# Kernel tuning notes

Measured on AMD Instinct MI355X. Metric: run time of the kernel, lower is better.

## Reference

```python
import math
import jax, jax.numpy as jnp
from jax import lax

D_MODEL = 2048
BATCH = 4
SEQ = 4096
DEPTH = 4

CHUNK = 64
Q_BLOCK = 128
N_MIXERS = 4
EPS = 1e-6
NEG_INF = -1e30

A_WIDTH = D_MODEL
A_HEADS = 16
A_HEAD_DIM = A_WIDTH // (2 * A_HEADS)
T5_BUCKETS = 32
T5_MAX_DIST = 128

B_HEADS = 4
B_DK = D_MODEL // 2 // B_HEADS
B_DV = D_MODEL // B_HEADS
B_GATE_RANK = 16
B_GATE_TAU = 16.0

C_WIDTH = D_MODEL
C_BLOCKS = 8
C_BLOCK_DIM = C_WIDTH // C_BLOCKS
C_CONV = 4
C_C = 8.0

D_HEADS = 16
D_Q_RANK = 512
D_KV_RANK = 512
D_NOPE = 128
D_ROPE = 64
D_V = 128
ROPE_THETA = 10000.0


def _n_layers_of(m):
    return (DEPTH - m + N_MIXERS - 1) // N_MIXERS


N_A = _n_layers_of(0)
N_B = _n_layers_of(1)
N_C = _n_layers_of(2)
N_D = _n_layers_of(3)


def _rmsnorm(x, g):
    xf = x.astype(jnp.float32)
    y = xf * lax.rsqrt(jnp.mean(xf * xf, axis=-1, keepdims=True) + EPS)
    return (y * g.astype(jnp.float32)).astype(x.dtype)


def _chunk_mask(qpos, kpos):
    return (kpos[None, :] // CHUNK) <= (qpos[:, None] // CHUNK)


def _t5_bucket(rel):
    nb = T5_BUCKETS // 2
    max_exact = nb // 2
    ret = jnp.where(rel > 0, nb, 0)
    n = jnp.abs(rel)
    nf = jnp.maximum(n, 1).astype(jnp.float32)
    large = max_exact + (jnp.log(nf / max_exact) / math.log(T5_MAX_DIST / max_exact)
                         * (nb - max_exact)).astype(jnp.int32)
    large = jnp.minimum(large, nb - 1)
    return ret + jnp.where(n < max_exact, n, large)


def _rope(x, pos):
    half = x.shape[-1] // 2
    inv = ROPE_THETA ** (-jnp.arange(half, dtype=jnp.float32) / half)
    ang = pos[:, None] * inv[None, :]
    cos = jnp.cos(ang)[None, :, None, :]
    sin = jnp.sin(ang)[None, :, None, :]
    xf = x.astype(jnp.float32)
    x1, x2 = xf[..., :half], xf[..., half:]
    return jnp.concatenate([x1 * cos - x2 * sin, x2 * cos + x1 * sin], axis=-1).astype(x.dtype)


def _diff_attention(h, w_in, qk_g, lam_vecs, subln_g, w_out, rel_bias, layer_idx):
    B, S, _ = h.shape
    H, d = A_HEADS, A_HEAD_DIM
    q, k, v, g = jnp.split(h @ w_in, 4, axis=-1)
    q = _rmsnorm(q.reshape(B, S, H, 2, d), qk_g[0]) * (d ** -0.5)
    k = _rmsnorm(k.reshape(B, S, H, 2, d), qk_g[1])
    v = v.reshape(B, S, H, 2 * d)
    lf = lam_vecs.astype(jnp.float32)
    lam_init = 0.8 - 0.6 * math.exp(-0.3 * layer_idx)
    lam = jnp.exp(jnp.sum(lf[0] * lf[1])) - jnp.exp(jnp.sum(lf[2] * lf[3])) + lam_init
    kpos = jnp.arange(S)
    nq = S // Q_BLOCK
    qb = q.reshape(B, nq, Q_BLOCK, H, 2, d).transpose(1, 0, 2, 3, 4, 5)

    def block(args):
        qblk, j = args
        qpos = j * Q_BLOCK + jnp.arange(Q_BLOCK)
        bias = rel_bias[_t5_bucket(kpos[None, :] - qpos[:, None])]
        s = (jnp.einsum('bqhtd,bkhtd->bthqk', qblk, k).astype(jnp.float32)
             + jnp.transpose(bias, (2, 0, 1)).astype(jnp.float32))
        s = jnp.where(_chunk_mask(qpos, kpos), s, NEG_INF)
        p = jax.nn.softmax(s, axis=-1)
        attn = p[:, 0] - lam * p[:, 1]
        return jnp.einsum('bhqk,bkhe->bqhe', attn.astype(v.dtype), v)

    o = lax.map(block, (qb, jnp.arange(nq)))
    o = o.transpose(1, 0, 2, 3, 4).reshape(B, S, H, 2 * d)
    o = _rmsnorm(o, subln_g) * (1.0 - lam_init)
    y = o.reshape(B, S, A_WIDTH) * jax.nn.silu(g)
    return y @ w_out


def _gla(h, w_in, w_gate, gate_bias, out_g, w_out):
    B, S, _ = h.shape
    H, dk, dv = B_HEADS, B_DK, B_DV
    nc = S // CHUNK
    q, k, v, g, lr = jnp.split(
        h @ w_in, [H * dk, 2 * H * dk, 2 * H * dk + H * dv, 2 * H * dk + 2 * H * dv], axis=-1)
    log_alpha = jax.nn.log_sigmoid((lr @ w_gate + gate_bias).astype(jnp.float32)) / B_GATE_TAU

    def chunks(t, e):
        return t.astype(jnp.float32).reshape(B, nc, CHUNK, H, e).transpose(1, 0, 2, 3, 4)

    qc = chunks(q, dk) * (dk ** -0.5)
    kc = chunks(k, dk)
    vc = chunks(v, dv)
    cum = jnp.cumsum(chunks(log_alpha, dk), axis=2)
    total = cum[:, :, -1]
    kc = kc * jnp.exp(total[:, :, None] - cum)

    def step(state, xs):
        qi, ki, vi, ti = xs
        state = jnp.exp(ti)[..., None] * state + jnp.einsum('bchk,bchv->bhkv', ki, vi)
        return state, jnp.einsum('bchk,bhkv->bchv', qi, state)

    s0 = jnp.zeros((B, H, dk, dv), jnp.float32)
    _, o = lax.scan(step, s0, (qc, kc, vc, total))
    o = o.transpose(1, 0, 2, 3, 4).reshape(B, S, H, dv)
    o = _rmsnorm(o, out_g).reshape(B, S, H * dv).astype(h.dtype)
    return (o * jax.nn.silu(g)) @ w_out


def _rglru(h, w_in, conv_w, conv_b, w_rg, b_rg, w_ig, b_ig, lam, w_out):
    B, S, _ = h.shape
    u, g = jnp.split(h @ w_in, 2, axis=-1)
    up = jnp.pad(u, ((0, 0), (C_CONV - 1, 0), (0, 0)))
    xc = conv_b + up[:, 0:S] * conv_w[0]
    for t in range(1, C_CONV):
        xc = xc + up[:, t:t + S] * conv_w[t]
    xb = xc.reshape(B, S, C_BLOCKS, C_BLOCK_DIM)
    r = jax.nn.sigmoid((jnp.einsum('bsnd,nde->bsne', xb, w_rg).reshape(B, S, C_WIDTH)
                        + b_rg).astype(jnp.float32))
    i = jax.nn.sigmoid((jnp.einsum('bsnd,nde->bsne', xb, w_ig).reshape(B, S, C_WIDTH)
                        + b_ig).astype(jnp.float32))
    log_a = -C_C * r * jax.nn.softplus(-lam.astype(jnp.float32))
    a = jnp.exp(log_a)
    xin = jnp.sqrt(-jnp.expm1(2.0 * log_a)) * (i * xc.astype(jnp.float32))

    def combine(left, right):
        a_l, b_l = left
        a_r, b_r = right
        return a_l * a_r, a_r * b_l + b_r

    _, hs = lax.associative_scan(combine, (a, xin), axis=1)
    y = hs.astype(h.dtype) * jax.nn.silu(g)
    return y @ w_out


def _chunk_causal_attention(q, k, v):
    B, S, H, dq = q.shape
    dv = v.shape[-1]
    nq = S // Q_BLOCK
    kpos = jnp.arange(S)
    qb = q.reshape(B, nq, Q_BLOCK, H, dq).transpose(1, 0, 2, 3, 4)

    def block(args):
        qblk, j = args
        qpos = j * Q_BLOCK + jnp.arange(Q_BLOCK)
        s = jnp.einsum('bqhd,bkhd->bhqk', qblk, k).astype(jnp.float32)
        s = jnp.where(_chunk_mask(qpos, kpos), s, NEG_INF)
        p = jax.nn.softmax(s, axis=-1)
        return jnp.einsum('bhqk,bkhe->bqhe', p.astype(v.dtype), v)

    o = lax.map(block, (qb, jnp.arange(nq)))
    return o.transpose(1, 0, 2, 3, 4).reshape(B, S, H, dv)


def _mla(h, w_in, q_lat_g, kv_lat_g, w_uq, w_ukv, qk_g, w_out):
    B, S, _ = h.shape
    H = D_HEADS
    dqk = D_NOPE + D_ROPE
    cq, ckv, k_pe, g = jnp.split(
        h @ w_in, [D_Q_RANK, D_Q_RANK + D_KV_RANK, D_Q_RANK + D_KV_RANK + D_ROPE], axis=-1)
    q = (_rmsnorm(cq, q_lat_g) @ w_uq).reshape(B, S, H, dqk)
    kv = (_rmsnorm(ckv, kv_lat_g) @ w_ukv).reshape(B, S, H, D_NOPE + D_V)
    k_nope, v = kv[..., :D_NOPE], kv[..., D_NOPE:]
    pos = jnp.arange(S, dtype=jnp.float32)
    q_nope = _rmsnorm(q[..., :D_NOPE], qk_g[0, :D_NOPE])
    q_pe = _rope(_rmsnorm(q[..., D_NOPE:], qk_g[0, D_NOPE:]), pos)
    k_nope = _rmsnorm(k_nope, qk_g[1, :D_NOPE])
    k_pe = _rope(_rmsnorm(k_pe, qk_g[1, D_NOPE:])[:, :, None, :], pos)
    q = jnp.concatenate([q_nope, q_pe], axis=-1) * (dqk ** -0.5)
    k = jnp.concatenate([k_nope, jnp.broadcast_to(k_pe, (B, S, H, D_ROPE))], axis=-1)
    o = _chunk_causal_attention(q, k, v)
    y = o.reshape(B, S, H * D_V) * jax.nn.silu(g)
    return y @ w_out


def setup_inputs(seed: int = 0) -> dict:
    key = jax.random.key(seed)
    ks = jax.random.split(key, 29)
    f32 = jnp.float32

    def nrm(k, shape, scale):
        return jax.random.normal(k, shape, f32) * scale

    def gain(k, shape):
        return 1.0 + 0.02 * jax.random.normal(k, shape, f32)

    a_in = 4 * A_WIDTH
    b_in = 2 * B_HEADS * B_DK + 2 * B_HEADS * B_DV + B_GATE_RANK
    c_in = 2 * C_WIDTH
    d_in = D_Q_RANK + D_KV_RANK + D_ROPE + D_HEADS * D_V
    u = jax.random.uniform(ks[20], (N_C, C_WIDTH), f32, minval=0.9, maxval=0.999)
    a0 = u ** (1.0 / C_C)
    c_lambda = jnp.log(a0) - jnp.log1p(-a0)
    return {
        "x": nrm(ks[0], (BATCH, SEQ, D_MODEL), 1.0),
        "norm_g": gain(ks[1], (DEPTH, D_MODEL)),
        "rel_bias": nrm(ks[2], (T5_BUCKETS, A_HEADS), 0.2),
        "a_w_in": nrm(ks[3], (N_A, D_MODEL, a_in), D_MODEL ** -0.5),
        "a_qk_g": gain(ks[4], (N_A, 2, A_HEAD_DIM)),
        "a_lambda": nrm(ks[5], (N_A, 4, A_HEAD_DIM), 0.1),
        "a_subln_g": gain(ks[6], (N_A, 2 * A_HEAD_DIM)),
        "a_w_out": nrm(ks[7], (N_A, A_WIDTH, D_MODEL), A_WIDTH ** -0.5),
        "b_w_in": nrm(ks[8], (N_B, D_MODEL, b_in), D_MODEL ** -0.5),
        "b_w_gate": nrm(ks[9], (N_B, B_GATE_RANK, B_HEADS * B_DK), B_GATE_RANK ** -0.5),
        "b_gate_bias": nrm(ks[10], (N_B, B_HEADS * B_DK), 0.1),
        "b_out_g": gain(ks[11], (N_B, B_DV)),
        "b_w_out": nrm(ks[12], (N_B, B_HEADS * B_DV, D_MODEL), (B_HEADS * B_DV) ** -0.5),
        "c_w_in": nrm(ks[13], (N_C, D_MODEL, c_in), D_MODEL ** -0.5),
        "c_conv_w": nrm(ks[14], (N_C, C_CONV, C_WIDTH), C_CONV ** -0.5),
        "c_conv_b": nrm(ks[15], (N_C, C_WIDTH), 0.02),
        "c_w_rgate": nrm(ks[16], (N_C, C_BLOCKS, C_BLOCK_DIM, C_BLOCK_DIM), C_BLOCK_DIM ** -0.5),
        "c_b_rgate": nrm(ks[17], (N_C, C_WIDTH), 0.02),
        "c_w_igate": nrm(ks[18], (N_C, C_BLOCKS, C_BLOCK_DIM, C_BLOCK_DIM), C_BLOCK_DIM ** -0.5),
        "c_b_igate": nrm(ks[19], (N_C, C_WIDTH), 0.02),
        "c_lambda": c_lambda,
        "c_w_out": nrm(ks[21], (N_C, C_WIDTH, D_MODEL), C_WIDTH ** -0.5),
        "d_w_in": nrm(ks[22], (N_D, D_MODEL, d_in), D_MODEL ** -0.5),
        "d_q_lat_g": gain(ks[23], (N_D, D_Q_RANK)),
        "d_kv_lat_g": gain(ks[24], (N_D, D_KV_RANK)),
        "d_w_uq": nrm(ks[25], (N_D, D_Q_RANK, D_HEADS * (D_NOPE + D_ROPE)), D_Q_RANK ** -0.5),
        "d_w_ukv": nrm(ks[26], (N_D, D_KV_RANK, D_HEADS * (D_NOPE + D_V)), D_KV_RANK ** -0.5),
        "d_qk_g": gain(ks[27], (N_D, 2, D_NOPE + D_ROPE)),
        "d_w_out": nrm(ks[28], (N_D, D_HEADS * D_V, D_MODEL), (D_HEADS * D_V) ** -0.5),
    }


def reference(x, norm_g, rel_bias,
              a_w_in, a_qk_g, a_lambda, a_subln_g, a_w_out,
              b_w_in, b_w_gate, b_gate_bias, b_out_g, b_w_out,
              c_w_in, c_conv_w, c_conv_b, c_w_rgate, c_b_rgate, c_w_igate, c_b_igate,
              c_lambda, c_w_out,
              d_w_in, d_q_lat_g, d_kv_lat_g, d_w_uq, d_w_ukv, d_qk_g, d_w_out):
    for i in range(DEPTH):
        m, j = i % N_MIXERS, i // N_MIXERS
        h = _rmsnorm(x, norm_g[i])
        if m == 0:
            y = _diff_attention(h, a_w_in[j], a_qk_g[j], a_lambda[j], a_subln_g[j],
# ... rest of the reference not shown
```

## Files before the change

kernel.hip:

```cpp
#include <hip/hip_runtime.h>
#include <hip/hip_cooperative_groups.h>
#include <cstdio>
#include <cstring>
namespace cg = cooperative_groups;

#define DI __device__ __forceinline__
#define LAS __attribute__((address_space(3)))
typedef unsigned short bf16_t;
typedef short bf16x8 __attribute__((ext_vector_type(8)));
typedef short s16x4 __attribute__((ext_vector_type(4)));
typedef float f32x2 __attribute__((ext_vector_type(2)));
typedef float f32x4 __attribute__((ext_vector_type(4)));
typedef float f32x16 __attribute__((ext_vector_type(16)));
typedef unsigned u32x2 __attribute__((ext_vector_type(2)));
typedef unsigned u32x4 __attribute__((ext_vector_type(4)));
typedef __bf16 bf16v2_t __attribute__((ext_vector_type(2)));

constexpr int MTOK = 16384, DM = 2048, SEQ = 4096;
constexpr float EPS = 1e-6f, LOG2E = 1.4426950408889634f;
constexpr size_t MiB = (size_t)1 << 20;
constexpr size_t W_A_IN = 0, W_A_OUT = 32 * MiB, W_B_IN = 40 * MiB, W_B_OUT = 65 * MiB, W_C_IN = 73 * MiB, W_C_GATE = 89 * MiB,
                 W_C_OUT = 91 * MiB, W_D_IN = 99 * MiB, W_D_UQKV = 112 * MiB, W_D_OUT = 119 * MiB, HBUF = 127 * MiB, ACT = 191 * MiB,
                 WS_END = 511 * MiB;
constexpr size_t LAT = 0;
// ... 125 lines not shown
            PG8_BAR; PG8_WAIT_L(0); PG8_MMA(0, 1, At, B1); PG8_BAR;
            PG8_LDA(At, 1, 1); PG8_STAGE(PG8_SA(1, 0), a3, voffA);
            PG8_BAR; PG8_WAIT_L(0); PG8_MMA(1, 0, At, B0); PG8_BAR; PG8_SCHED;
            PG8_STAGE(PG8_SB(1, 1), b3 + hstepB, voffB);
            PG8_WAIT_V(6); PG8_BAR; PG8_MMA(1, 1, At, B1); PG8_BAR;
        }
        E(acc, cur, wr, wc, fr, fq, pre);
        if (!has_next) break;
#pragma unroll
        for (int a = 0; a < 2; ++a)
#pragma unroll
            for (int b = 0; b < 2; ++b)
#pragma unroll
                for (int m = 0; m < 4; ++m)
#pragma unroll
                    for (int n = 0; n < 2; ++n) acc[a][b][m][n] = (f32x4){0.f, 0.f, 0.f, 0.f};
        cur = nxt; cA = nA; cB = nB; ++ui; E.prefetch(cur, wr, fr, pre);
    }
    PG8_WAIT_V(0);
    if (wr == 0) PG8_BAR;
    PG8_BAR;
#undef PG8_SA
#undef PG8_SB
#undef PG8_STAGE
#undef PG8_LDA
#undef PG8_LDB
#undef PG8_MMA
#undef PG8_WAIT_V
#undef PG8_WAIT_L
#undef PG8_BAR
#undef PG8_SCHED
}

typedef f32x4 Acc[2][2][4][2];
struct EpiStore {
    bf16_t* O; int ldc; const float* ssq;
    DI void prefetch(const Unit& u, int wr, int fr, float (&pre)[8]) const {
#pragma unroll
        for (int i = 0; i < 8; ++i) pre[i] = ssq ? ssq[u.pm * BM + wr * 64 + fr + (i >> 2) * HALF + (i & 3) * 16] : 0.f; }
    DI void operator()(const Acc& acc, const Unit& u, int wr, int wc, int fr, int fq, const float (&pre)[8]) const {
        const int row0 = u.pm * BM + wr * 64 + fr, col0 = u.pn * BM + wc * 32 + 8 * fq;
#pragma unroll
        for (int ai = 0; ai < 2; ++ai)
#pragma unroll
            for (int m = 0; m < 4; ++m) { bf16_t* rowp = O + (size_t)(row0 + ai * HALF + m * 16) * ldc + col0;
                const float rs = ssq ? rsqrtf(pre[ai * 4 + m] * (1.f / DM) + EPS) : 1.f;
#pragma unroll
                for (int bj = 0; bj < 2; ++bj) { const f32x4 v0 = acc[ai][bj][m][0] * rs, v1 = acc[ai][bj][m][1] * rs;
                    u32x4 w; w.x = pk2(v0[0], v0[1]); w.y = pk2(v0[2], v0[3]); w.z = pk2(v1[0], v1[1]); w.w = pk2(v1[2], v1[3]);
                    *(u32x4*)(rowp + bj * HALF) = w; } }
    }
};
struct EpiStoreA {
    bf16_t* O; const float* qkg;
    DI void prefetch(const Unit&, int, int, float (&pre)[8]) const {
#pragma unroll
        for (int i = 0; i < 8; ++i) pre[i] = 0.f; }
    DI void operator()(const Acc& acc, const Unit& u, int wr, int wc, int fr, int fq, const float (&pre)[8]) const {
        const int row0 = u.pm * BM + wr * 64 + fr, col0 = u.pn * BM + wc * 64 + 8 * fq;
        const bool nrm = u.pn < 16;
        f32x4 gn[2][2];
        if (nrm) { const float* gp = qkg + (u.pn < 8 ? 0 : 64) + 8 * fq; const float gs = u.pn < 8 ? 0.125f * LOG2E : 1.f;
#pragma unroll
            for (int bj = 0; bj < 2; ++bj) { gn[bj][0] = *(const f32x4*)(gp + 32 * bj) * gs; gn[bj][1] = *(const f32x4*)(gp + 32 * bj + 4) * gs; } }
#pragma unroll
        for (int ai = 0; ai < 2; ++ai)
#pragma unroll
            for (int m = 0; m < 4; ++m) { bf16_t* rowp = O + (size_t)(row0 + ai * HALF + m * 16) * 8192 + col0;
                f32x4 v[2][2];
#pragma unroll
                for (int bj = 0; bj < 2; ++bj) { v[bj][0] = acc[ai][bj][m][0]; v[bj][1] = acc[ai][bj][m][1]; }
                if (nrm) { float ss = 0.f;
#pragma unroll
                    for (int bj = 0; bj < 2; ++bj)
#pragma unroll
                        for (int n = 0; n < 2; ++n) ss += v[bj][n][0] * v[bj][n][0] + v[bj][n][1] * v[bj][n][1] + v[bj][n][2] * v[bj][n][2] + v[bj][n][3] * v[bj][n][3];
                    ss += __shfl_xor(ss, 16); ss += __shfl_xor(ss, 32);
                    const float sc = rsqrtf(ss * (1.f / 64.f) + EPS);
#pragma unroll
                    for (int bj = 0; bj < 2; ++bj) { v[bj][0] = v[bj][0] * sc * gn[bj][0]; v[bj][1] = v[bj][1] * sc * gn[bj][1]; } }
#pragma unroll
                for (int bj = 0; bj < 2; ++bj) { u32x4 w; w.x = pk2(v[bj][0][0], v[bj][0][1]); w.y = pk2(v[bj][0][2], v[bj][0][3]); w.z = pk2(v[bj][1][0], v[bj][1][1]); w.w = pk2(v[bj][1][2], v[bj][1][3]);
                    *(u32x4*)(rowp + 32 * bj) = w; } }
    }
};
struct EpiStoreD {
    bf16_t* lat; bf16_t* g; const float* ssq; float* ssql;
    DI void prefetch(const Unit& u, int wr, int fr, float (&pre)[8]) const {
#pragma unroll
        for (int i = 0; i < 8; ++i) pre[i] = ssq[u.pm * BM + wr * 64 + fr + (i >> 2) * HALF + (i & 3) * 16]; }
    DI void operator()(const Acc& acc, const Unit& u, int wr, int wc, int fr, int fq, const float (&pre)[8]) const {
        const int row0 = u.pm * BM + wr * 64 + fr, col0 = u.pn * BM + wc * 32 + 8 * fq;
#pragma unroll
        for (int ai = 0; ai < 2; ++ai)
#pragma unroll
            for (int m = 0; m < 4; ++m) { const size_t row = (size_t)(row0 + ai * HALF + m * 16);
                const float rs = rsqrtf(pre[ai * 4 + m] * (1.f / DM) + EPS); float ss = 0.f;
#pragma unroll
                for (int bj = 0; bj < 2; ++bj) { const f32x4 v0 = acc[ai][bj][m][0] * rs, v1 = acc[ai][bj][m][1] * rs;
                    ss += v0[0] * v0[0] + v0[1] * v0[1] + v0[2] * v0[2] + v0[3] * v0[3] + v1[0] * v1[0] + v1[1] * v1[1] + v1[2] * v1[2] + v1[3] * v1[3];
                    u32x4 w; w.x = pk2(v0[0], v0[1]); w.y = pk2(v0[2], v0[3]); w.z = pk2(v1[0], v1[1]); w.w = pk2(v1[2], v1[3]);
                    const int col = col0 + bj * HALF;
                    if (col < 1088) *(u32x4*)(lat + row * 1088 + col) = w;
                    else if (col < 3136) *(u32x4*)(g + row * 2048 + (col - 1088)) = w; }
                if (u.pn < 4) { ss += __shfl_xor(ss, 16); ss += __shfl_xor(ss, 32); if (fq == 0) atomicAdd(ssql + (u.pn >> 1) * MTOK + row, ss); } }
    }
};
struct EpiStoreU {
    bf16_t* O; const float* ssql;
    DI void prefetch(const Unit& u, int wr, int fr, float (&pre)[8]) const {
        const float* sq = ssql + (u.pn >= 12 ? MTOK : 0);
#pragma unroll
        for (int i = 0; i < 8; ++i) pre[i] = sq[u.pm * BM + wr * 64 + fr + (i >> 2) * HALF + (i & 3) * 16]; }
    DI void operator()(const Acc& acc, const Unit& u, int wr, int wc, int fr, int fq, const float (&pre)[8]) const {
        const int row0 = u.pm * BM + wr * 64 + fr, col0 = u.pn * BM + wc * 32 + 8 * fq;
        const float* sq = ssql + (u.pn >= 12 ? MTOK : 0);
#pragma unroll
        for (int ai = 0; ai < 2; ++ai)
#pragma unroll
            for (int m = 0; m < 4; ++m) { bf16_t* rowp = O + (size_t)(row0 + ai * HALF + m * 16) * 7168 + col0;
                const float rs = rsqrtf(pre[ai * 4 + m] * (1.f / 512.f) + EPS);
#pragma unroll
                for (int bj = 0; bj < 2; ++bj) { const f32x4 v0 = acc[ai][bj][m][0] * rs, v1 = acc[ai][bj][m][1] * rs;
                    u32x4 w; w.x = pk2(v0[0], v0[1]); w.y = pk2(v0[2], v0[3]); w.z = pk2(v1[0], v1[1]); w.w = pk2(v1[2], v1[3]);
// ... 33 lines not shown
    DI void operator()(const Acc& acc, const Unit& u, int wr, int wc, int fr, int fq, const float (&pre)[8]) const {
        const int row0 = u.pm * BM + wr * 64 + fr, f0 = (u.pn >> 1) * 256 + (u.pn & 1) * 128 + wc * 32 + 8 * fq;
#pragma unroll
        for (int n = 0; n < 2; ++n) {
            const f32x4 br = *(const f32x4*)(brg + f0 + 4 * n), bi = *(const f32x4*)(big + f0 + 4 * n), sp = *(const f32x4*)(sp8t + f0 + 4 * n);
#pragma unroll
            for (int ai = 0; ai < 2; ++ai)
#pragma unroll
                for (int m = 0; m < 4; ++m) { const size_t o = (size_t)(row0 + ai * HALF + m * 16) * DM + f0 + 4 * n;
                    const u32x2 xw = *(const u32x2*)(xc + o);
                    const float xv[4] = {__uint_as_float(xw.x << 16), __uint_as_float(xw.x & 0xffff0000u), __uint_as_float(xw.y << 16), __uint_as_float(xw.y & 0xffff0000u)};
                    u32x4 w;
#pragma unroll
                    for (int e = 0; e < 4; ++e) { const float r = sigm(acc[ai][0][m][n][e] + br[e]), ig = sigm(acc[ai][1][m][n][e] + bi[e]);
                        const float la = -sp[e] * r, uu = -2.f * la;
                        const float om = uu * (1.f - uu * 0.5f * (1.f - uu * (1.f / 3.f) * (1.f - uu * 0.25f * (1.f - uu * 0.2f * (1.f - uu * (1.f / 6.f))))));
                        w[e] = pk2(la, sqrtf(fmaxf(om, 0.f)) * ig * xv[e]); }
                    *(u32x4*)(ax + o) = w; __builtin_amdgcn_sched_barrier(0); }
        }
    }
};
}

template <int MODE, class Epi>
DI void run_gemm(LAS unsigned char* lds, const bf16_t* A, const bf16_t* Bt, int N, int K, int lda, const Epi& E) {
    asm volatile("" : "+s"(K));
    pg8::Sched<MODE> S; S.init(MTOK, N, (int)gridDim.x, (int)blockIdx.x, lda, K);
    pg8::gemm_phase(lds, A, Bt, K, lda, S, E);
    __syncthreads();
}

DI void phase_convert(const Params& p, LAS unsigned char* lds) {
    LAS float* sm = (LAS float*)lds;
    const int tid = otid();
    for (int t = blockIdx.x; t < p.ntiles; t += gridDim.x) {
        int j = 0; while (j + 1 < p.njobs && p.jobs[j + 1].tile0 <= t) ++j;
        const float* src = p.jobs[j].src; bf16_t* dst = p.jobs[j].dst; const int K = p.jobs[j].K, N = p.jobs[j].N, ldw = p.jobs[j].ldw, ntn = p.jobs[j].ntn;
        const int tt = t - p.jobs[j].tile0, tn = tt % ntn, tk = tt / ntn, n0 = tn * 64, k0 = tk * 256;
        { const int n4 = (tid & 15) * 4, kr = tid >> 4; f32x4 v[8];
#pragma unroll
          for (int i = 0; i < 8; ++i) v[i] = (n0 + n4 < N) ? __builtin_nontemporal_load((const f32x4*)(src + (size_t)(k0 + kr + 32 * i) * ldw + n0 + n4)) : (f32x4){0.f, 0.f, 0.f, 0.f};
#pragma unroll
          for (int i = 0; i < 8; ++i) { LAS float* d = sm + (kr + 32 * i) * 65 + n4; d[0] = v[i][0]; d[1] = v[i][1]; d[2] = v[i][2]; d[3] = v[i][3]; } }
        __syncthreads();
        { const int nr = tid >> 3, kq = tid & 7;
#pragma unroll
          for (int jj = 0; jj < 4; ++jj) { const int kc = (kq + 8 * jj) * 8; float f[8];
#pragma unroll
              for (int e = 0; e < 8; ++e) f[e] = sm[(kc + e) * 65 + nr];
              if (p.jobs[j].kscale) { const float* ks = p.jobs[j].kscale + k0 + kc;
#pragma unroll
                  for (int e = 0; e < 8; ++e) f[e] *= ks[e]; }
              int nrow = n0 + nr; if (p.jobs[j].pad) { const int jl = nrow & 255; nrow = (nrow & ~255) + 128 * ((jl >> 5) & 1) + 32 * (jl >> 6) + (jl & 31); }
              if (j >= 2) __builtin_nontemporal_store(pack8(f), (u32x4*)(dst + (size_t)nrow * K + k0 + kc));
              else *(u32x4*)(dst + (size_t)nrow * K + k0 + kc) = pack8(f); } }
        __syncthreads();
    }
}

DI int t5_bucket(int rel) {
    const int n = rel < 0 ? -rel : rel; int b;
    if (n < 8) b = n; else b = 8 + (n >= 12) + (n >= 16) + (n >= 23) + (n >= 32) + (n >= 46) + (n >= 64) + (n >= 91);
    return (rel > 0 ? 16 : 0) + b;
}
DI void phase_bias_table(const Params& p) {
    float* tb = (float*)(p.ws + X_BIAS);
    float* sp8 = (float*)(p.ws + X_SP8); float* ssq = (float*)(p.ws + X_SSQ);
    for (int i = blockIdx.x * 512 + otid(); i < 5 * MTOK; i += gridDim.x * 512) ssq[i] = 0.f;
    for (int i = blockIdx.x * 512 + otid(); i < 16 * 192 + 2048; i += gridDim.x * 512) {
        if (i < 16 * 192) { const int h = i / 192, idx = i % 192; tb[i] = (p.in[2][t5_bucket(idx - 128) * 16 + h] - p.in[2][15 * 16 + h]) * LOG2E; }
        else sp8[i - 16 * 192] = 8.f * log1pf(expf(-p.in[20][i - 16 * 192]));
    }
}

DI void phase_rmsnorm(const float* x, const float* g, bf16_t* out) {
    const int tid = otid(), lane = tid & 63, gw = blockIdx.x * 8 + (tid >> 6), nw = gridDim.x * 8;
    for (int row = gw; row < MTOK; row += nw) {
        const f32x4* xr = (const f32x4*)(x + (size_t)row * DM); f32x4 v[8]; float ss = 0.f;
#pragma unroll
        for (int i = 0; i < 4; ++i) { v[2 * i] = xr[i * 128 + lane * 2]; v[2 * i + 1] = xr[i * 128 + lane * 2 + 1]; }
#pragma unroll
        for (int i = 0; i < 8; ++i) ss += v[i][0] * v[i][0] + v[i][1] * v[i][1] + v[i][2] * v[i][2] + v[i][3] * v[i][3];
        ss = wsum(ss); const float sc = rsqrtf(ss * (1.f / DM) + EPS);
#pragma unroll
        for (int i = 0; i < 4; ++i) { const int c = i * 512 + lane * 8; const f32x4 g0 = *(const f32x4*)(g + c), g1 = *(const f32x4*)(g + c + 4);
            u32x4 w; w.x = pk2(v[2 * i][0] * sc * g0[0], v[2 * i][1] * sc * g0[1]); w.y = pk2(v[2 * i][2] * sc * g0[2], v[2 * i][3] * sc * g0[3]);
            w.z = pk2(v[2 * i + 1][0] * sc * g1[0], v[2 * i + 1][1] * sc * g1[1]); w.w = pk2(v[2 * i + 1][2] * sc * g1[2], v[2 * i + 1][3] * sc * g1[3]);
            *(u32x4*)(out + (size_t)row * DM + c) = w; }
    }
}

DI void phase_qknorm_a(const Params& p) {
    bf16_t* big = (bf16_t*)(p.ws + ACT); const float* qkg = p.in[4];
    const int tid = otid(), lane = tid & 63, gw = blockIdx.x * 8 + (tid >> 6), nw = gridDim.x * 8;
    float gq[8], gk[8];
#pragma unroll
    for (int e = 0; e < 8; ++e) { gq[e] = qkg[(lane & 7) * 8 + e] * (0.125f * LOG2E); gk[e] = qkg[64 + (lane & 7) * 8 + e]; }
    for (int row = gw; row < MTOK; row += nw) {
#pragma unroll
        for (int i = 0; i < 8; ++i) {
            bf16_t* ptr = big + (size_t)row * 8192 + i * 512 + lane * 8; float f[8]; unpack8(*(const u32x4*)ptr, f);
            float ss = 0.f;
#pragma unroll
            for (int e = 0; e < 8; ++e) ss += f[e] * f[e];
            ss += __shfl_xor(ss, 1); ss += __shfl_xor(ss, 2); ss += __shfl_xor(ss, 4);
            const float sc = rsqrtf(ss * (1.f / 64.f) + EPS);
#pragma unroll
            for (int e = 0; e < 8; ++e) f[e] = f[e] * sc * (i < 4 ? gq[e] : gk[e]);
            *(u32x4*)ptr = pack8(f);
        }
    }
}

template <int DQK, int KA8, int DV, bool BIAS, bool JOINT>
DI void attn_core(LAS unsigned char* lds, const bf16_t* Qrow, const bf16_t* KpA, int ldkA, const bf16_t* KpB, int ldkB, const bf16_t* Vp, int ldv,
                  int qb, int wid, int lane, const float* qng  , f32x16 (&O)[DV / 32]) {
    constexpr int KROW = DQK * 2 + 16, VROW = DV * 2 + 64  , KC = DQK / 8, VC = DV / 8, NKC = 64 * KC, NVC = 64 * VC, NL = (NKC + NVC) / 512, STG = 64 * (KROW + VROW);
    static_assert(NKC % 512 == 0 && NVC % 512 == 0, "loader split");
    const int tid = otid(), l32 = lane & 31, hh = lane >> 5, i16 = lane & 15, tq = i16 >> 2, tp = i16 & 3, blk = (lane >> 4) & 1;
    const int q0w = qb * 256 + wid * 32, nkt = 4 * qb + 4, myc = q0w >> 6;
    bf16x8 qf[DQK / 16];
#pragma unroll
    for (int s = 0; s < DQK / 16; ++s) qf[s] = *(const bf16x8*)(Qrow + 16 * s + 8 * hh);
    if constexpr (DQK == 192) {
// ... 549 lines not shown
    unsigned sum, cnt, mine, sp = 0u;
    for (;;) {
        sum = 0u; cnt = 0u; mine = 0u;
#pragma unroll
        for (unsigned j = 0; j < 16; ++j) { const unsigned c = xb_ld(&bar[XB_XCNT(j)]); sum += c; cnt += (c > 0u) ? 1u : 0u; mine = (j == x) ? c : mine; }
        if (sum == G) break;
        __builtin_amdgcn_s_sleep(1);
        if ((++sp & 255u) == 0u) { if (xb_ld(&bar[XB_TMO])) break; if (sp > XB_SPIN_CAP) { atomicAdd(&bar[XB_TMO], 1u); break; } }
    }
    nloc = mine > 0u ? mine : 1u; nx = cnt > 0u ? cnt : 1u;
}
DI void xcd_barrier(const XcdBarrier& b0) {
    asm volatile("s_waitcnt vmcnt(0)" ::: "memory");
    __syncthreads();
    if (otid() == 0) {
        XcdBarrier b; b.bar = b0.bar; b.st = b0.st; b.x = xb_xcc_id();
        unsigned* bar = b.bar;
        __builtin_amdgcn_s_waitcnt(0);
        unsigned nloc = b.st[0], nx = b.st[1];
        if (nloc == 0u) { xcd_barrier_complete(bar, b.x, nloc, nx); b.st[0] = nloc; b.st[1] = nx; }
        const unsigned old = xb_add(&bar[XB_XSUB(b.x)], 1u);
        const unsigned gen = old / nloc;
        if (old + 1u == (gen + 1u) * nloc) {
            __builtin_amdgcn_fence(__ATOMIC_RELEASE, "agent");
            asm volatile("s_waitcnt vmcnt(0)" ::: "memory");
            const unsigned og = xb_add(&bar[XB_TOP], 1u);
            const unsigned tg = og / nx;
            if (og + 1u == (tg + 1u) * nx) xb_add(&bar[XB_TOPGEN], 1u);
            else XB_SPIN(xb_ld(&bar[XB_TOPGEN]) == tg, bar);
            __builtin_amdgcn_fence(__ATOMIC_ACQUIRE, "agent");
            xb_add(&bar[XB_XGEN(b.x)], 1u);
            asm volatile("s_waitcnt vmcnt(0)" ::: "memory");
        } else {
            XB_SPIN(xb_ld(&bar[XB_XGEN(b.x)]) == gen, bar);
            __builtin_amdgcn_fence(__ATOMIC_ACQUIRE, "agent");
            asm volatile("s_waitcnt vmcnt(0)" ::: "memory");
        }
    }
    __syncthreads();
}

__global__ __launch_bounds__(512, 2) void mega(const Params p) {
    extern __shared__ __attribute__((aligned(16))) unsigned char shm[];
    LAS unsigned char* lds = (LAS unsigned char*)shm;
    cg::grid_group grid = cg::this_grid();
    volatile LAS unsigned* bst = (volatile LAS unsigned*)(lds + 131072 + 1024);
    if (threadIdx.x == 0) { bst[0] = 0u; bst[1] = 0u; }
    __syncthreads();
    XcdBarrier xb = xcd_barrier_post((unsigned*)(p.ws + WS_BAR), bst); xb.x = 0;
    if constexpr ((PHMASK >> 0) & 1) { phase_convert(p, lds); }
    if constexpr ((REPMASK >> 0) & 1) { __syncthreads(); phase_convert(p, lds); }
    if constexpr ((PHMASK >> 1) & 1) { phase_bias_table(p); }
    if constexpr ((REPMASK >> 1) & 1) { __syncthreads(); phase_bias_table(p); }
    if constexpr ((PHMASK >> 2) & 1) { phase_rmsnorm(p.in[0], p.in[1], (bf16_t*)(uni(p.ws) + HBUF)); }
    if constexpr ((REPMASK >> 2) & 1) { __syncthreads(); phase_rmsnorm(p.in[0], p.in[1], (bf16_t*)(uni(p.ws) + HBUF)); }
    if (p.njobs < 0) grid.sync();
    xcd_barrier(xb);
    if constexpr ((PHMASK >> 3) & 1) { { pg8::EpiStoreA E{(bf16_t*)(uni(p.ws) + ACT), p.in[4]}; run_gemm<0>(lds, (bf16_t*)(uni(p.ws) + HBUF), (const bf16_t*)(uni(p.ws) + W_A_IN), 8192, 2048, 2048, E); } }
    if constexpr ((REPMASK >> 3) & 1) { __syncthreads(); { pg8::EpiStoreA E{(bf16_t*)(uni(p.ws) + ACT), p.in[4]}; run_gemm<0>(lds, (bf16_t*)(uni(p.ws) + HBUF), (const bf16_t*)(uni(p.ws) + W_A_IN), 8192, 2048, 2048, E); } }
    xcd_barrier(xb);
    if constexpr ((PHMASK >> 5) & 1) { phase_attn_a(p, lds); }
    if constexpr ((REPMASK >> 5) & 1) { __syncthreads(); phase_attn_a(p, lds); }
    xcd_barrier(xb);
    if constexpr ((PHMASK >> 6) & 1) { { pg8::EpiResid<false, false, true, true> E{p.in[0], nullptr, nullptr, (bf16_t*)(uni(p.ws) + XG), (float*)(uni(p.ws) + X_SSQ)}; run_gemm<0>(lds, (bf16_t*)(uni(p.ws) + HBUF), (const bf16_t*)(uni(p.ws) + W_A_OUT), 2048, 2048, 2048, E); } }
    if constexpr ((REPMASK >> 6) & 1) { __syncthreads(); { pg8::EpiResid<false, false, true, true> E{p.in[0], nullptr, nullptr, (bf16_t*)(uni(p.ws) + XG), (float*)(uni(p.ws) + X_SSQ)}; run_gemm<0>(lds, (bf16_t*)(uni(p.ws) + HBUF), (const bf16_t*)(uni(p.ws) + W_A_OUT), 2048, 2048, 2048, E); } }
    xcd_barrier(xb);
    if constexpr ((PHMASK >> 8) & 1) { { pg8::EpiStore E{(bf16_t*)(uni(p.ws) + ACT), 6400, (const float*)(uni(p.ws) + X_SSQ)}; run_gemm<0>(lds, (const bf16_t*)(uni(p.ws) + XG), (const bf16_t*)(uni(p.ws) + W_B_IN), 6144, 2048, 2048, E); } }
    if constexpr ((REPMASK >> 8) & 1) { __syncthreads(); { pg8::EpiStore E{(bf16_t*)(uni(p.ws) + ACT), 6400, (const float*)(uni(p.ws) + X_SSQ)}; run_gemm<0>(lds, (const bf16_t*)(uni(p.ws) + XG), (const bf16_t*)(uni(p.ws) + W_B_IN), 6144, 2048, 2048, E); } }
    xcd_barrier(xb);
    if constexpr ((PHMASK >> 9) & 1) { phase_gla_prep(p, lds); }
    if constexpr ((REPMASK >> 9) & 1) { __syncthreads(); phase_gla_prep(p, lds); }
    xcd_barrier(xb);
    if constexpr ((PHMASK >> 10) & 1) { phase_gla_scan(p, lds); }
    if constexpr ((REPMASK >> 10) & 1) { __syncthreads(); phase_gla_scan(p, lds); }
    xcd_barrier(xb);
    if constexpr ((PHMASK >> 11) & 1) { phase_gla_post(p); }
    if constexpr ((REPMASK >> 11) & 1) { __syncthreads(); phase_gla_post(p); }
    xcd_barrier(xb);
    if constexpr ((PHMASK >> 12) & 1) { { pg8::EpiResid<true, false, true, true> E{nullptr, (const bf16_t*)(uni(p.ws) + XG), nullptr, (bf16_t*)(uni(p.ws) + XG), (float*)(uni(p.ws) + X_SSQ) + MTOK}; run_gemm<0>(lds, (bf16_t*)(uni(p.ws) + HBUF), (const bf16_t*)(uni(p.ws) + W_B_OUT), 2048, 2048, 2048, E); } }
    if constexpr ((REPMASK >> 12) & 1) { __syncthreads(); { pg8::EpiResid<true, false, true, true> E{nullptr, (const bf16_t*)(uni(p.ws) + XG), nullptr, (bf16_t*)(uni(p.ws) + XG), (float*)(uni(p.ws) + X_SSQ) + MTOK}; run_gemm<0>(lds, (bf16_t*)(uni(p.ws) + HBUF), (const bf16_t*)(uni(p.ws) + W_B_OUT), 2048, 2048, 2048, E); } }
    xcd_barrier(xb);
    if constexpr ((PHMASK >> 14) & 1) { { pg8::EpiStore E{(bf16_t*)(uni(p.ws) + ACT), 4096, (const float*)(uni(p.ws) + X_SSQ) + MTOK}; run_gemm<0>(lds, (const bf16_t*)(uni(p.ws) + XG), (const bf16_t*)(uni(p.ws) + W_C_IN), 4096, 2048, 2048, E); } }
    if constexpr ((REPMASK >> 14) & 1) { __syncthreads(); { pg8::EpiStore E{(bf16_t*)(uni(p.ws) + ACT), 4096, (const float*)(uni(p.ws) + X_SSQ) + MTOK}; run_gemm<0>(lds, (const bf16_t*)(uni(p.ws) + XG), (const bf16_t*)(uni(p.ws) + W_C_IN), 4096, 2048, 2048, E); } }
    xcd_barrier(xb);
    if constexpr ((PHMASK >> 15) & 1) { phase_conv(p); }
    if constexpr ((REPMASK >> 15) & 1) { __syncthreads(); phase_conv(p); }
    xcd_barrier(xb);
    if constexpr ((PHMASK >> 16) & 1) { { pg8::EpiGates E{(bf16_t*)(uni(p.ws) + HBUF), p.in[17], p.in[19], (const float*)(uni(p.ws) + X_SP8), (unsigned*)(uni(p.ws) + ACT + 128 * MiB)}; run_gemm<2>(lds, (bf16_t*)(uni(p.ws) + HBUF), (const bf16_t*)(uni(p.ws) + W_C_GATE), 4096, 256, 2048, E); } }
    if constexpr ((REPMASK >> 16) & 1) { __syncthreads(); { pg8::EpiGates E{(bf16_t*)(uni(p.ws) + HBUF), p.in[17], p.in[19], (const float*)(uni(p.ws) + X_SP8), (unsigned*)(uni(p.ws) + ACT + 128 * MiB)}; run_gemm<2>(lds, (bf16_t*)(uni(p.ws) + HBUF), (const bf16_t*)(uni(p.ws) + W_C_GATE), 4096, 256, 2048, E); } }
    xcd_barrier(xb);
    if constexpr ((PHMASK >> 17) & 1) { phase_lru_scan(p, lds); }
    if constexpr ((REPMASK >> 17) & 1) { __syncthreads(); phase_lru_scan(p, lds); }
    xcd_barrier(xb);
    if constexpr ((PHMASK >> 18) & 1) { { pg8::EpiResid<true, false, true, true> E{nullptr, (const bf16_t*)(uni(p.ws) + XG), nullptr, (bf16_t*)(uni(p.ws) + XG), (float*)(uni(p.ws) + X_SSQ) + 2 * MTOK}; run_gemm<0>(lds, (bf16_t*)(uni(p.ws) + HBUF), (const bf16_t*)(uni(p.ws) + W_C_OUT), 2048, 2048, 2048, E); } }
    if constexpr ((REPMASK >> 18) & 1) { __syncthreads(); { pg8::EpiResid<true, false, true, true> E{nullptr, (const bf16_t*)(uni(p.ws) + XG), nullptr, (bf16_t*)(uni(p.ws) + XG), (float*)(uni(p.ws) + X_SSQ) + 2 * MTOK}; run_gemm<0>(lds, (bf16_t*)(uni(p.ws) + HBUF), (const bf16_t*)(uni(p.ws) + W_C_OUT), 2048, 2048, 2048, E); } }
    xcd_barrier(xb);
    if constexpr ((PHMASK >> 20) & 1) { { pg8::EpiStoreD E{(bf16_t*)(uni(p.ws) + LAT), (bf16_t*)(uni(p.ws) + HBUF), (const float*)(uni(p.ws) + X_SSQ) + 2 * MTOK, (float*)(uni(p.ws) + X_SSQ) + 3 * MTOK}; run_gemm<0>(lds, (const bf16_t*)(uni(p.ws) + XG), (const bf16_t*)(uni(p.ws) + W_D_IN), 3328, 2048, 2048, E); } }
    if constexpr ((REPMASK >> 20) & 1) { __syncthreads(); { pg8::EpiStoreD E{(bf16_t*)(uni(p.ws) + LAT), (bf16_t*)(uni(p.ws) + HBUF), (const float*)(uni(p.ws) + X_SSQ) + 2 * MTOK, (float*)(uni(p.ws) + X_SSQ) + 3 * MTOK}; run_gemm<0>(lds, (const bf16_t*)(uni(p.ws) + XG), (const bf16_t*)(uni(p.ws) + W_D_IN), 3328, 2048, 2048, E); } }
    xcd_barrier(xb);
    if constexpr ((PHMASK >> 22) & 1) { { pg8::EpiStoreU E{(bf16_t*)(uni(p.ws) + ACT), (const float*)(uni(p.ws) + X_SSQ) + 3 * MTOK}; run_gemm<1>(lds, (const bf16_t*)(uni(p.ws) + LAT), (const bf16_t*)(uni(p.ws) + W_D_UQKV), 7168, 512, 1088, E); } }
    if constexpr ((REPMASK >> 22) & 1) { __syncthreads(); { pg8::EpiStoreU E{(bf16_t*)(uni(p.ws) + ACT), (const float*)(uni(p.ws) + X_SSQ) + 3 * MTOK}; run_gemm<1>(lds, (const bf16_t*)(uni(p.ws) + LAT), (const bf16_t*)(uni(p.ws) + W_D_UQKV), 7168, 512, 1088, E); } }
    xcd_barrier(xb);
    if constexpr ((PHMASK >> 23) & 1) { phase_mla_qk(p); }
    if constexpr ((REPMASK >> 23) & 1) { __syncthreads(); phase_mla_qk(p); }
    xcd_barrier(xb);
    if constexpr ((PHMASK >> 24) & 1) { phase_attn_d(p, lds); }
    if constexpr ((REPMASK >> 24) & 1) { __syncthreads(); phase_attn_d(p, lds); }
    xcd_barrier(xb);
    if constexpr ((PHMASK >> 25) & 1) { { pg8::EpiResid<true, true, false, false> E{nullptr, (const bf16_t*)(uni(p.ws) + XG), uni(p.out), nullptr, nullptr}; run_gemm<0>(lds, (bf16_t*)(uni(p.ws) + HBUF), (const bf16_t*)(uni(p.ws) + W_D_OUT), 2048, 2048, 2048, E); } }
    if constexpr ((REPMASK >> 25) & 1) { __syncthreads(); { pg8::EpiResid<true, true, false, false> E{nullptr, (const bf16_t*)(uni(p.ws) + XG), uni(p.out), nullptr, nullptr}; run_gemm<0>(lds, (bf16_t*)(uni(p.ws) + HBUF), (const bf16_t*)(uni(p.ws) + W_D_OUT), 2048, 2048, 2048, E); } }
#ifdef XSYNC
    for (int i = 0; i < XSYNC; ++i) xcd_barrier(xb);
#endif
}

extern "C" void kernel_launch(void* const* d_in, const int* in_sizes, int n_in, void* d_out, int out_size, void* d_ws, size_t ws_size, hipStream_t stream) {
    static int grid_blocks = 0;
    if (!grid_blocks) {
        int dev = 0, cus = 0, per_cu = 0;
        hipGetDevice(&dev);
        hipDeviceGetAttribute(&cus, hipDeviceAttributeMultiprocessorCount, dev);
        hipFuncSetAttribute((const void*)mega, hipFuncAttributeMaxDynamicSharedMemorySize, LDS_BYTES);
        hipOccupancyMaxActiveBlocksPerMultiprocessor(&per_cu, (const void*)mega, 512, LDS_BYTES);
        if (per_cu < 1) per_cu = 1;
        grid_blocks = cus * per_cu;
        if (ws_size < EXTRA + 65536 + 5 * 65536) fprintf(stderr, "kernel_launch: workspace too small (%zu < %zu)\n", ws_size, (size_t)WS_END);
    }
    Params p; memset(&p, 0, sizeof(p));
    for (int i = 0; i < 29; ++i) p.in[i] = (const float*)d_in[i];
    p.out = (float*)d_out; p.ws = (unsigned char*)d_ws;
    unsigned char* ws = (unsigned char*)d_ws;
    int nj = 0, tiles = 0;
    auto add = [&](const float* src, size_t dst_off, int K, int N, int ldw, int npad) {
        TJob& j = p.jobs[nj++]; j.src = src; j.dst = (bf16_t*)(ws + dst_off); j.kscale = nullptr; j.K = K; j.N = N; j.ldw = ldw; j.ntn = npad / 64; j.tile0 = tiles; j.pad = 0; tiles += (npad / 64) * (K / 256);
    };
    add(p.in[3], W_A_IN, 2048, 8192, 8192, 8192); p.jobs[0].pad = 1;
    add(p.in[7], W_A_OUT, 2048, 2048, 2048, 2048);
    add(p.in[8], W_B_IN, 2048, 6160, 6160, 6400); p.jobs[nj - 1].kscale = p.in[1] + 2048;
    add(p.in[12], W_B_OUT, 2048, 2048, 2048, 2048);
    add(p.in[13], W_C_IN, 2048, 4096, 4096, 4096); p.jobs[nj - 1].kscale = p.in[1] + 4096;
    add(p.in[21], W_C_OUT, 2048, 2048, 2048, 2048);
    add(p.in[22], W_D_IN, 2048, 3136, 3136, 3328); p.jobs[nj - 1].kscale = p.in[1] + 6144;
    add(p.in[25], W_D_UQKV, 512, 3072, 3072, 3072); p.jobs[nj - 1].kscale = p.in[23];
    add(p.in[26], W_D_UQKV + (size_t)3072 * 512 * 2, 512, 4096, 4096, 4096); p.jobs[nj - 1].kscale = p.in[24];
    add(p.in[28], W_D_OUT, 2048, 2048, 2048, 2048);
    for (int n = 0; n < 8; ++n) for (int half = 0; half < 2; ++half) for (int bj = 0; bj < 2; ++bj)
        add(p.in[bj ? 18 : 16] + (size_t)n * 65536 + half * 128, W_C_GATE + ((size_t)((n * 2 + half) * 256 + 128 * bj)) * 256 * 2, 256, 128, 256, 128);
    p.njobs = nj; p.ntiles = tiles;
    hipMemsetAsync(ws + WS_BAR, 0, XCD_BAR_WORDS * 4, stream);
    void* args[] = {(void*)&p};
    hipError_t e = hipLaunchCooperativeKernel((const void*)mega, dim3(grid_blocks), dim3(512), args, LDS_BYTES, stream);
    if (e != hipSuccess) fprintf(stderr, "cooperative launch failed: %s (grid %d)\n", hipGetErrorString(e), grid_blocks);
}
```

Measured before the change: 4.035 ms.

## Fold layer-0 RMSNorm into the input GEMM and keep x as bf16 residual

Layer 0 no longer runs a separate RMSNorm pass. A new phase converts x to bf16 and records per-row sum of squares. The norm gain is folded into the W_A_IN weight conversion, and the row rsqrt scale is applied in the A-input GEMM epilogue, matching how the later layers already work. The first residual add now reads the bf16 copy of x instead of the fp32 input, which cuts memory traffic but makes the residual stream bf16 from the start. Nontemporal stores in the weight-conversion phase are also dropped.

```diff
diff --git a/kernel.hip b/kernel.hip
--- a/kernel.hip
+++ b/kernel.hip
@@ -201,10 +201,10 @@
     }
 };
 struct EpiStoreA {
-    bf16_t* O; const float* qkg;
-    DI void prefetch(const Unit&, int, int, float (&pre)[8]) const {
-#pragma unroll
-        for (int i = 0; i < 8; ++i) pre[i] = 0.f; }
+    bf16_t* O; const float* qkg; const float* ssq;
+    DI void prefetch(const Unit& u, int wr, int fr, float (&pre)[8]) const {
+#pragma unroll
+        for (int i = 0; i < 8; ++i) pre[i] = ssq[u.pm * BM + wr * 64 + fr + (i >> 2) * HALF + (i & 3) * 16]; }
     DI void operator()(const Acc& acc, const Unit& u, int wr, int wc, int fr, int fq, const float (&pre)[8]) const {
         const int row0 = u.pm * BM + wr * 64 + fr, col0 = u.pn * BM + wc * 64 + 8 * fq;
         const bool nrm = u.pn < 16;
@@ -216,9 +216,9 @@
         for (int ai = 0; ai < 2; ++ai)
 #pragma unroll
             for (int m = 0; m < 4; ++m) { bf16_t* rowp = O + (size_t)(row0 + ai * HALF + m * 16) * 8192 + col0;
-                f32x4 v[2][2];
-#pragma unroll
-                for (int bj = 0; bj < 2; ++bj) { v[bj][0] = acc[ai][bj][m][0]; v[bj][1] = acc[ai][bj][m][1]; }
+                f32x4 v[2][2]; const float rs = rsqrtf(pre[ai * 4 + m] * (1.f / DM) + EPS);
+#pragma unroll
+                for (int bj = 0; bj < 2; ++bj) { v[bj][0] = acc[ai][bj][m][0] * rs; v[bj][1] = acc[ai][bj][m][1] * rs; }
                 if (nrm) { float ss = 0.f;
 #pragma unroll
                     for (int bj = 0; bj < 2; ++bj)
@@ -358,8 +358,7 @@
 #pragma unroll
                   for (int e = 0; e < 8; ++e) f[e] *= ks[e]; }
               int nrow = n0 + nr; if (p.jobs[j].pad) { const int jl = nrow & 255; nrow = (nrow & ~255) + 128 * ((jl >> 5) & 1) + 32 * (jl >> 6) + (jl & 31); }
-              if (j >= 2) __builtin_nontemporal_store(pack8(f), (u32x4*)(dst + (size_t)nrow * K + k0 + kc));
-              else *(u32x4*)(dst + (size_t)nrow * K + k0 + kc) = pack8(f); } }
+              *(u32x4*)(dst + (size_t)nrow * K + k0 + kc) = pack8(f); } }
         __syncthreads();
     }
 }
@@ -376,6 +375,22 @@
     for (int i = blockIdx.x * 512 + otid(); i < 16 * 192 + 2048; i += gridDim.x * 512) {
         if (i < 16 * 192) { const int h = i / 192, idx = i % 192; tb[i] = (p.in[2][t5_bucket(idx - 128) * 16 + h] - p.in[2][15 * 16 + h]) * LOG2E; }
         else sp8[i - 16 * 192] = 8.f * log1pf(expf(-p.in[20][i - 16 * 192]));
+    }
+}
+
+DI void phase_x0(const float* x, bf16_t* out, float* ssq) {
+    const int tid = otid(), lane = tid & 63, gw = blockIdx.x * 8 + (tid >> 6), nw = gridDim.x * 8;
+    for (int row = gw; row < MTOK; row += nw) {
+        const f32x4* xr = (const f32x4*)(x + (size_t)row * DM); f32x4 v[8]; float ss = 0.f;
+#pragma unroll
+        for (int i = 0; i < 4; ++i) { v[2 * i] = __builtin_nontemporal_load(xr + i * 128 + lane * 2); v[2 * i + 1] = __builtin_nontemporal_load(xr + i * 128 + lane * 2 + 1); }
+#pragma unroll
+        for (int i = 0; i < 8; ++i) ss += v[i][0] * v[i][0] + v[i][1] * v[i][1] + v[i][2] * v[i][2] + v[i][3] * v[i][3];
+        ss = wsum(ss);
+        if (lane == 0) ssq[row] = ss;
+#pragma unroll
+        for (int i = 0; i < 4; ++i) { u32x4 w; w.x = pk2(v[2 * i][0], v[2 * i][1]); w.y = pk2(v[2 * i][2], v[2 * i][3]); w.z = pk2(v[2 * i + 1][0], v[2 * i + 1][1]); w.w = pk2(v[2 * i + 1][2], v[2 * i + 1][3]);
+            *(u32x4*)(out + (size_t)row * DM + i * 512 + lane * 8) = w; }
     }
 }
 
@@ -1031,18 +1046,18 @@
     if constexpr ((REPMASK >> 0) & 1) { __syncthreads(); phase_convert(p, lds); }
     if constexpr ((PHMASK >> 1) & 1) { phase_bias_table(p); }
     if constexpr ((REPMASK >> 1) & 1) { __syncthreads(); phase_bias_table(p); }
-    if constexpr ((PHMASK >> 2) & 1) { phase_rmsnorm(p.in[0], p.in[1], (bf16_t*)(uni(p.ws) + HBUF)); }
+    if constexpr ((PHMASK >> 2) & 1) { phase_x0(p.in[0], (bf16_t*)(uni(p.ws) + XG), (float*)(uni(p.ws) + X_SSQ) + 5 * MTOK); }
     if constexpr ((REPMASK >> 2) & 1) { __syncthreads(); phase_rmsnorm(p.in[0], p.in[1], (bf16_t*)(uni(p.ws) + HBUF)); }
     if (p.njobs < 0) grid.sync();
     xcd_barrier(xb);
-    if constexpr ((PHMASK >> 3) & 1) { { pg8::EpiStoreA E{(bf16_t*)(uni(p.ws) + ACT), p.in[4]}; run_gemm<0>(lds, (bf16_t*)(uni(p.ws) + HBUF), (const bf16_t*)(uni(p.ws) + W_A_IN), 8192, 2048, 2048, E); } }
-    if constexpr ((REPMASK >> 3) & 1) { __syncthreads(); { pg8::EpiStoreA E{(bf16_t*)(uni(p.ws) + ACT), p.in[4]}; run_gemm<0>(lds, (bf16_t*)(uni(p.ws) + HBUF), (const bf16_t*)(uni(p.ws) + W_A_IN), 8192, 2048, 2048, E); } }
+    if constexpr ((PHMASK >> 3) & 1) { { pg8::EpiStoreA E{(bf16_t*)(uni(p.ws) + ACT), p.in[4], (const float*)(uni(p.ws) + X_SSQ) + 5 * MTOK}; run_gemm<0>(lds, (const bf16_t*)(uni(p.ws) + XG), (const bf16_t*)(uni(p.ws) + W_A_IN), 8192, 2048, 2048, E); } }
+    if constexpr ((REPMASK >> 3) & 1) { __syncthreads(); { pg8::EpiStoreA E{(bf16_t*)(uni(p.ws) + ACT), p.in[4], (const float*)(uni(p.ws) + X_SSQ) + 5 * MTOK}; run_gemm<0>(lds, (const bf16_t*)(uni(p.ws) + XG), (const bf16_t*)(uni(p.ws) + W_A_IN), 8192, 2048, 2048, E); } }
     xcd_barrier(xb);
     if constexpr ((PHMASK >> 5) & 1) { phase_attn_a(p, lds); }
     if constexpr ((REPMASK >> 5) & 1) { __syncthreads(); phase_attn_a(p, lds); }
     xcd_barrier(xb);
-    if constexpr ((PHMASK >> 6) & 1) { { pg8::EpiResid<false, false, true, true> E{p.in[0], nullptr, nullptr, (bf16_t*)(uni(p.ws) + XG), (float*)(uni(p.ws) + X_SSQ)}; run_gemm<0>(lds, (bf16_t*)(uni(p.ws) + HBUF), (const bf16_t*)(uni(p.ws) + W_A_OUT), 2048, 2048, 2048, E); } }
-    if constexpr ((REPMASK >> 6) & 1) { __syncthreads(); { pg8::EpiResid<false, false, true, true> E{p.in[0], nullptr, nullptr, (bf16_t*)(uni(p.ws) + XG), (float*)(uni(p.ws) + X_SSQ)}; run_gemm<0>(lds, (bf16_t*)(uni(p.ws) + HBUF), (const bf16_t*)(uni(p.ws) + W_A_OUT), 2048, 2048, 2048, E); } }
+    if constexpr ((PHMASK >> 6) & 1) { { pg8::EpiResid<true, false, true, true> E{nullptr, (const bf16_t*)(uni(p.ws) + XG), nullptr, (bf16_t*)(uni(p.ws) + XG), (float*)(uni(p.ws) + X_SSQ)}; run_gemm<0>(lds, (bf16_t*)(uni(p.ws) + HBUF), (const bf16_t*)(uni(p.ws) + W_A_OUT), 2048, 2048, 2048, E); } }
+    if constexpr ((REPMASK >> 6) & 1) { __syncthreads(); { pg8::EpiResid<true, false, true, true> E{nullptr, (const bf16_t*)(uni(p.ws) + XG), nullptr, (bf16_t*)(uni(p.ws) + XG), (float*)(uni(p.ws) + X_SSQ)}; run_gemm<0>(lds, (bf16_t*)(uni(p.ws) + HBUF), (const bf16_t*)(uni(p.ws) + W_A_OUT), 2048, 2048, 2048, E); } }
     xcd_barrier(xb);
     if constexpr ((PHMASK >> 8) & 1) { { pg8::EpiStore E{(bf16_t*)(uni(p.ws) + ACT), 6400, (const float*)(uni(p.ws) + X_SSQ)}; run_gemm<0>(lds, (const bf16_t*)(uni(p.ws) + XG), (const bf16_t*)(uni(p.ws) + W_B_IN), 6144, 2048, 2048, E); } }
     if constexpr ((REPMASK >> 8) & 1) { __syncthreads(); { pg8::EpiStore E{(bf16_t*)(uni(p.ws) + ACT), 6400, (const float*)(uni(p.ws) + X_SSQ)}; run_gemm<0>(lds, (const bf16_t*)(uni(p.ws) + XG), (const bf16_t*)(uni(p.ws) + W_B_IN), 6144, 2048, 2048, E); } }
@@ -1103,7 +1118,7 @@
         hipOccupancyMaxActiveBlocksPerMultiprocessor(&per_cu, (const void*)mega, 512, LDS_BYTES);
         if (per_cu < 1) per_cu = 1;
         grid_blocks = cus * per_cu;
-        if (ws_size < EXTRA + 65536 + 5 * 65536) fprintf(stderr, "kernel_launch: workspace too small (%zu < %zu)\n", ws_size, (size_t)WS_END);
+        if (ws_size < EXTRA + 65536 + 6 * 65536) fprintf(stderr, "kernel_launch: workspace too small (%zu < %zu)\n", ws_size, (size_t)WS_END);
     }
     Params p; memset(&p, 0, sizeof(p));
     for (int i = 0; i < 29; ++i) p.in[i] = (const float*)d_in[i];
@@ -1113,7 +1128,7 @@
     auto add = [&](const float* src, size_t dst_off, int K, int N, int ldw, int npad) {
         TJob& j = p.jobs[nj++]; j.src = src; j.dst = (bf16_t*)(ws + dst_off); j.kscale = nullptr; j.K = K; j.N = N; j.ldw = ldw; j.ntn = npad / 64; j.tile0 = tiles; j.pad = 0; tiles += (npad / 64) * (K / 256);
     };
-    add(p.in[3], W_A_IN, 2048, 8192, 8192, 8192); p.jobs[0].pad = 1;
+    add(p.in[3], W_A_IN, 2048, 8192, 8192, 8192); p.jobs[0].pad = 1; p.jobs[0].kscale = p.in[1];
     add(p.in[7], W_A_OUT, 2048, 2048, 2048, 2048);
     add(p.in[8], W_B_IN, 2048, 6160, 6160, 6400); p.jobs[nj - 1].kscale = p.in[1] + 2048;
     add(p.in[12], W_B_OUT, 2048, 2048, 2048, 2048);
```

Result: no change. 3.981 ms (-1.3%).
